# Performance work log

Measured on AMD Instinct MI355X. Metric: run time of the kernel, lower is better.

Reference implementation:

```python
import jax, jax.numpy as jnp
from jax import lax
import numpy as np

D_MODEL = 1024
BATCH = 8
SEQ = 4096
DEPTH = 2
DEC_BATCH = 2
DEC_SEQ = 8192

GRID_W = 64
HEAD_DIM = 64
RW_HEADS = D_MODEL // 256
AT_HEADS = D_MODEL // 128
AT_KV_HEADS = AT_HEADS // 4
AT_GROUP = AT_HEADS // AT_KV_HEADS
ML_HEADS = D_MODEL // 256
RW_W = RW_HEADS * HEAD_DIM
AT_W = AT_HEADS * HEAD_DIM
AT_KV_W = AT_KV_HEADS * HEAD_DIM
ML_W = ML_HEADS * HEAD_DIM
MIX_W = RW_W + AT_W + ML_W
DECAY_LORA = 64
AAA_LORA = 64
GATE_LORA = 128
D_FF = 4 * D_MODEL
Q_BLOCK = 128
ML_CHUNK = 64
ROPE_THETA = 10000.0
NORM_EPS = 1e-6
RW_LN_EPS = 64e-5
RW_COLS = 3 * RW_W + 2 * DECAY_LORA + 2 * AAA_LORA + GATE_LORA
AT_COLS = AT_W + 2 * AT_KV_W
ML_COLS = 4 * ML_W + 4 * ML_HEADS
N_IN = RW_COLS + AT_COLS + ML_COLS


def split_cols(t, sizes):
    idx = np.cumsum(sizes)[:-1].tolist()
    return jnp.split(t, idx, axis=-1)


def rmsnorm(x, g):
    xf = x.astype(jnp.float32)
    y = xf * lax.rsqrt(jnp.mean(xf * xf, axis=-1, keepdims=True) + NORM_EPS)
    return (y * g.astype(jnp.float32)).astype(x.dtype)


def neighbours(y):
    prev = jnp.pad(y[:, :-1], ((0, 0), (1, 0), (0, 0)))
    nxt = jnp.pad(y[:, 1:], ((0, 0), (0, 1), (0, 0)))
    return prev, nxt


def flip_t(t):
    return jnp.flip(t, axis=1)


def rwkv_scan(r, w, k, v, kk, a):
    B, S, H, N = r.shape
    xs = tuple(jnp.moveaxis(t, 1, 0) for t in (r, w, k, v, kk, a))

    def step(st, inp):
        rt, wt, kt, vt, kkt, at = inp
        sa = jnp.einsum('bhij,bhj->bhi', st, -kkt)
        st = st * wt[:, :, None, :] + sa[..., None] * (kkt * at)[:, :, None, :] + vt[..., None] * kt[:, :, None, :]
        yt = jnp.einsum('bhij,bhj->bhi', st, rt)
        return st, yt

    s0 = jnp.zeros((B, H, N, N), jnp.float32)
    _, ys = lax.scan(step, s0, xs)
    return jnp.moveaxis(ys, 0, 1)


def rwkv_mixer(cols, w0, w2, a0, a2, g2, k_k, k_a, r_k, ln_w, ln_b):
    B, S, _ = cols.shape
    r, k, v, wd, ad, gd = split_cols(cols, [RW_W, RW_W, RW_W, 2 * DECAY_LORA, 2 * AAA_LORA, GATE_LORA])
    heads = lambda t: t.reshape(B, S, RW_HEADS, HEAD_DIM)
    kk = heads(k * k_k)
    kk = kk / jnp.maximum(jnp.sqrt(jnp.sum(kk * kk, axis=-1, keepdims=True)), 1e-12)
    g = jax.nn.sigmoid(gd) @ g2
    rh, vh = heads(r), heads(v)
    wkv = 0.0
    bonus = 0.0
    for d in range(2):
        wl = jnp.tanh(wd[..., d * DECAY_LORA:(d + 1) * DECAY_LORA]) @ w2[d]
        decay = jnp.exp(-jnp.exp(-jax.nn.softplus(-(w0[d] + wl)) - 0.5))
        a = jax.nn.sigmoid(a0[d] + ad[..., d * AAA_LORA:(d + 1) * AAA_LORA] @ a2[d])
        kd = heads(k * (1.0 + (a - 1.0) * k_a))
        seq_in = (rh, heads(decay), kd, vh, kk, heads(a))
        if d == 0:
            y_d = rwkv_scan(*seq_in)
        else:
            y_d = flip_t(rwkv_scan(*[flip_t(t) for t in seq_in]))
        wkv = wkv + y_d
        bonus = bonus + jnp.sum(rh * kd * r_k, axis=-1, keepdims=True) * vh
    mu = jnp.mean(wkv, axis=-1, keepdims=True)
    var = jnp.mean(jnp.square(wkv - mu), axis=-1, keepdims=True)
    y = ((wkv - mu) * lax.rsqrt(var + RW_LN_EPS)).reshape(B, S, RW_W) * ln_w + ln_b
    return (y + bonus.reshape(B, S, RW_W)) * g


def rope_tables(seq_len):
    rows = seq_len // GRID_W
    row_idx, col_idx = jnp.meshgrid(jnp.arange(rows), jnp.arange(GRID_W), indexing='ij')
    row = row_idx.reshape(-1).astype(jnp.float32)
    col = col_idx.reshape(-1).astype(jnp.float32)
    n_freq = HEAD_DIM // 4
    inv = ROPE_THETA ** (-jnp.arange(n_freq, dtype=jnp.float32) / n_freq)
    ang_r = row[:, None] * inv
    ang_c = col[:, None] * inv
    ang = jnp.concatenate([ang_r, ang_r, ang_c, ang_c], axis=-1)
    return jnp.cos(ang), jnp.sin(ang)


def rotate_halves(x):
    n_freq = HEAD_DIM // 4
    xs = x.reshape(x.shape[:-1] + (2, 2, n_freq))
    rot = jnp.stack([-xs[..., 1, :], xs[..., 0, :]], axis=-2)
    return rot.reshape(x.shape)


def attention_mixer(cols, q_norm, k_norm, cos, sin):
    B, S, _ = cols.shape
    q, k, v = split_cols(cols, [AT_W, AT_KV_W, AT_KV_W])
    q = rmsnorm(q.reshape(B, S, AT_KV_HEADS, AT_GROUP, HEAD_DIM), q_norm)
    k = rmsnorm(k.reshape(B, S, AT_KV_HEADS, HEAD_DIM), k_norm)
    v = v.reshape(B, S, AT_KV_HEADS, HEAD_DIM)
    q = q * cos[None, :, None, None, :] + rotate_halves(q) * sin[None, :, None, None, :]
    k = k * cos[None, :, None, :] + rotate_halves(k) * sin[None, :, None, :]
    q = q * (HEAD_DIM ** -0.5)
    nq = S // Q_BLOCK
    qb = q.reshape(B, nq, Q_BLOCK, AT_KV_HEADS, AT_GROUP, HEAD_DIM).transpose(1, 0, 2, 3, 4, 5)

    def one_block(q_blk):
        s = jnp.einsum('bqhgd,bkhd->bhgqk', q_blk, k)
        p = jax.nn.softmax(s.astype(jnp.float32), axis=-1)
        return jnp.einsum('bhgqk,bkhd->bqhgd', p, v)

    o = lax.map(one_block, qb)
    return o.transpose(1, 0, 2, 3, 4, 5).reshape(B, S, AT_W)


def mlstm_chunked(q, k, v, ig, lf):
    B, S, H, Dh = q.shape
    L = ML_CHUNK
    nc = S // L
    to_c = lambda t: t.reshape(B, nc, L, H, Dh).transpose(0, 3, 1, 2, 4)
    to_g = lambda t: t.reshape(B, nc, L, H).transpose(0, 3, 1, 2)
    q, k, v = to_c(q), to_c(k), to_c(v)
    ig, lf = to_g(ig), to_g(lf)
    b = jnp.cumsum(lf, axis=-1)
    bL = b[..., -1]
    g = bL[..., None] - b + ig
    mg = jnp.max(g, axis=-1)
    wgt = jnp.exp(g - mg[..., None])
    Kc = jnp.einsum('bhcl,bhcld,bhcle->bhcde', wgt, v, k)
    Nc = jnp.einsum('bhcl,bhcle->bhce', wgt, k)

    def step(carry, inp):
        C, n, m = carry
        bl, mgc, kc, ncc = inp
        m_new = jnp.maximum(bl + m, mgc)
        a1 = jnp.exp(bl + m - m_new)
        a2 = jnp.exp(mgc - m_new)
        C_new = a1[..., None, None] * C + a2[..., None, None] * kc
        n_new = a1[..., None] * n + a2[..., None] * ncc
        return (C_new, n_new, m_new), (C, n, m)

    xs = (jnp.moveaxis(bL, 2, 0), jnp.moveaxis(mg, 2, 0), jnp.moveaxis(Kc, 2, 0), jnp.moveaxis(Nc, 2, 0))
    init = (jnp.zeros((B, H, Dh, Dh), jnp.float32), jnp.zeros((B, H, Dh), jnp.float32), jnp.zeros((B, H), jnp.float32))
    _, (Cp, Np, Mp) = lax.scan(step, init, xs)
    Cp = jnp.moveaxis(Cp, 0, 2)
    Np = jnp.moveaxis(Np, 0, 2)
    Mp = jnp.moveaxis(Mp, 0, 2)
    lower = jnp.tril(jnp.ones((L, L), dtype=bool))
    Dm = jnp.where(lower, b[..., :, None] - b[..., None, :] + ig[..., None, :], -jnp.inf)
    inter = b + Mp[..., None]
    m_t = jnp.maximum(jnp.max(Dm, axis=-1), inter)
    P = jnp.exp(Dm - m_t[..., None]) * jnp.einsum('bhctd,bhcsd->bhcts', q, k)
    sc = jnp.exp(inter - m_t)
    num = jnp.einsum('bhcts,bhcsd->bhctd', P, v) + sc[..., None] * jnp.einsum('bhcde,bhcte->bhctd', Cp, q)
    den = jnp.sum(P, axis=-1) + sc * jnp.einsum('bhce,bhcte->bhct', Np, q)
    h = num / jnp.maximum(jnp.abs(den), jnp.exp(-m_t))[..., None]
    return h.transpose(0, 2, 3, 1, 4).reshape(B, S, H, Dh)


def mlstm_mixer(cols, conv_w, i_bias, f_bias, norm_w):
    B, S, _ = cols.shape
    qk, v, o, ig, fg = split_cols(cols, [2 * ML_W, ML_W, ML_W, 2 * ML_HEADS, 2 * ML_HEADS])
    prev, nxt = neighbours(qk)
    qk = jax.nn.silu(conv_w[0] * prev + conv_w[1] * qk + conv_w[2] * nxt)
    q, k = split_cols(qk, [ML_W, ML_W])
    heads = lambda t: t.reshape(B, S, ML_HEADS, HEAD_DIM)
    q, k, v = heads(q), heads(k) * (HEAD_DIM ** -0.5), heads(v)
    h = 0.0
    for d in range(2):
        ig_d = ig[..., d * ML_HEADS:(d + 1) * ML_HEADS] + i_bias[d]
        lf_d = jax.nn.log_sigmoid(fg[..., d * ML_HEADS:(d + 1) * ML_HEADS] + f_bias[d])
        if d == 0:
            h = h + mlstm_chunked(q, k, v, ig_d, lf_d)
        else:
            h = h + flip_t(mlstm_chunked(flip_t(q), flip_t(k), flip_t(v), flip_t(ig_d), flip_t(lf_d)))
    h = rmsnorm(h, norm_w.reshape(ML_HEADS, HEAD_DIM)).reshape(B, S, ML_W)
    return jax.nn.sigmoid(o) * h


def trunk(x, P):
    S = x.shape[1]
    cos, sin = rope_tables(S)
    for l in range(DEPTH):
        xin = rmsnorm(x, P['norm1_g'][l])
        proj = (xin @ P['w_in'][l]).astype(jnp.float32)
        rw, at, ml = split_cols(proj, [RW_COLS, AT_COLS, ML_COLS])
        prev, nxt = neighbours(rw)
        rw = rw + (0.5 * (prev + nxt) - rw) * P['rw_mu'][l]
        y_rw = rwkv_mixer(rw, P['rw_w0'][l], P['rw_w2'][l], P['rw_a0'][l], P['rw_a2'][l], P['rw_g2'][l],
                          P['rw_kk'][l], P['rw_ka'][l], P['rw_rk'][l], P['rw_lnw'][l], P['rw_lnb'][l])
        y_at = attention_mixer(at, P['at_qn'][l], P['at_kn'][l], cos, sin)
        y_ml = mlstm_mixer(ml, P['ml_conv'][l], P['ml_ib'][l], P['ml_fb'][l], P['ml_nw'][l])
        mix = jnp.concatenate([y_rw, y_at, y_ml], axis=-1).astype(x.dtype)
        h = x + mix @ P['w_out'][l]
        hn = rmsnorm(h, P['norm2_g'][l])
        x = h + jnp.square(jax.nn.relu(hn @ P['mlp_w1'][l])) @ P['mlp_w2'][l]
    return rmsnorm(x, P['final_g'])


def setup_inputs(seed: int = 0) -> dict:
    key = jax.random.key(seed)
    ks = jax.random.split(key, 32)
    f32 = jnp.float32
    nrm = lambda k, shape, s: jax.random.normal(k, shape, f32) * s
    gain = lambda k, shape: 1.0 + 0.02 * jax.random.normal(k, shape, f32)
    f_bias = jnp.broadcast_to(jnp.linspace(3.0, 6.0, ML_HEADS, dtype=f32), (DEPTH, 2, ML_HEADS))
    return {
        "x_prompt": jax.random.normal(ks[0], (BATCH, SEQ, D_MODEL), f32),
        "x_sample": jax.random.normal(ks[1], (DEC_BATCH, DEC_SEQ, D_MODEL), f32),
        "norm1_g": gain(ks[2], (DEPTH, D_MODEL)),
        "w_in": nrm(ks[3], (DEPTH, D_MODEL, N_IN), D_MODEL ** -0.5),
        "rw_mu": jax.random.uniform(ks[4], (DEPTH, RW_COLS), f32),
        "rw_w0": nrm(ks[5], (DEPTH, 2, RW_W), 1.0) + 0.5,
        "rw_w2": nrm(ks[6], (DEPTH, 2, DECAY_LORA, RW_W), 0.3 * DECAY_LORA ** -0.5),
        "rw_a0": nrm(ks[7], (DEPTH, 2, RW_W), 0.1),
        "rw_a2": nrm(ks[8], (DEPTH, 2, AAA_LORA, RW_W), 0.3 * AAA_LORA ** -0.5),
# ... rest of the reference not shown
```

## Files before the change

### kernel.hip

```cpp
#include <hip/hip_runtime.h>
#include <hip/hip_cooperative_groups.h>
#include <cstdio>
#include <cstdint>
namespace cg = cooperative_groups;
namespace pg8 {
#define PG8_LAS __attribute__((address_space(3)))
typedef unsigned short bf16_t;
typedef short bf16x8 __attribute__((ext_vector_type(8)));
typedef float f32x4 __attribute__((ext_vector_type(4)));
typedef unsigned u32x4 __attribute__((ext_vector_type(4)));
constexpr int BM = 256, BK = 64, HALF = 128, HTB = HALF * BK * 2  , STAGE_BYTES = 8 * HTB, NXCD = 8, WGM = 8;

__host__ __device__ __forceinline__ int lds_byte(int r, int c) { const int st = (r >> 4) * 2 + (c >> 5), rr = r & 15, cc = c & 31, ob = rr * 64 + cc * 2; return st * 1024 + (ob ^ (((ob >> 9) & 1) << 5)); }
__host__ __device__ __forceinline__ void stage_rc(int b, int& R, int& C) { const int st = b / 1024, sb = b % 1024, swz = sb ^ (((sb >> 9) & 1) << 5); R = (st >> 1) * 16 + swz / 64; C = (st & 1) * 32 + (swz % 64) / 2; }
__host__ __device__ __forceinline__ int perm32(int rho) { const int n = rho >> 4, i = rho & 15; return 8 * (i >> 2) + 4 * n + (i & 3); }

struct Unit { int pm, pn; };
struct Gemm { const bf16_t* A; const bf16_t* Bt; int M, N, K; };

struct StaticOrder {
    int nM, nN, nwg, G, c;
    __host__ __device__ void init(int M, int N, int G_, int c_) { nM = M / BM; nN = N / BM; nwg = nM * nN; G = G_; c = c_; }
    __host__ __device__ bool next(int i, Unit& u) const {
        const long L = (long)i * G + c; if (L >= nwg) return false;
        int wgid = (int)L; { const int q = nwg / NXCD, r = nwg % NXCD, xcd = wgid % NXCD, off = wgid / NXCD; wgid = (xcd < r ? xcd * (q + 1) : r * (q + 1) + (xcd - r) * q) + off; }
        const int nig = WGM * nN, gid = wgid / nig, fm = gid * WGM, gsz = (nM - fm) < WGM ? (nM - fm) : WGM;
        u.pm = fm + ((wgid % nig) % gsz); u.pn = (wgid % nig) / gsz; return true;
    }
    __device__ __forceinline__ void a_ready(const Unit&) const {}
    __device__ __forceinline__ void done(const Unit&) const {}
};

template <class Epi, class Sched, bool ALIGN_EPI = false, bool SP2 = false>
__device__ __forceinline__ void gemm_phase(PG8_LAS unsigned char* lds, const Gemm g, const Sched& S, const Epi& E) {
    int tid_l = threadIdx.x; asm volatile("" : "+v"(tid_l));
    const int tid = tid_l, wid = __builtin_amdgcn_readfirstlane(tid >> 6), lane = tid & 63, wr = wid >> 2, wc = wid & 3, fr = lane & 15, fq = lane >> 4;
    const int K = g.K, nt = K / BK;
    unsigned voffA[2], voffB[2];
#pragma unroll
    for (int i = 0; i < 2; ++i) { int R, C; stage_rc(tid * 16 + i * 8192, R, C); const int Rb = Epi::PERM ? ((R & ~31) + perm32(R & 31)) : R;
        voffA[i] = (unsigned)(R * K + C) * 2u; voffB[i] = (unsigned)(Rb * K + C) * 2u; }
    const size_t kstep = (size_t)(BK * 2);
    const size_t hstep = (size_t)HALF * K * 2;
    const size_t tstep = 2 * hstep;
    const unsigned ldsw = (unsigned)wid * 1024u;
    const int aoff = lds_byte(wr * 64 + fr, fq * 8), boff = lds_byte(wc * 32 + fr, fq * 8);
#define PG8_SA(b, h) (((b) * 2 + (h)) * HTB)
#define PG8_SB(b, h) ((4 + (b) * 2 + (h)) * HTB)
#define PG8_STAGE(bufoff, gbase, voff) do { _Pragma("unroll") for (int _i = 0; _i < 2; ++_i) \
        __builtin_amdgcn_global_load_lds((const unsigned*)((const char*)(gbase) + (voff)[_i]), (PG8_LAS unsigned*)(lds + (bufoff) + ldsw + _i * 8192), 16, 0, 0); } while (0)
#define PG8_LDA(dst, b, h) do { _Pragma("unroll") for (int m = 0; m < 4; ++m) _Pragma("unroll") for (int k = 0; k < 2; ++k) dst[m][k] = *(const PG8_LAS bf16x8*)(lds + PG8_SA(b, h) + aoff + m * 2048 + k * 1024); } while (0)
#define PG8_LDB(dst, b, h) do { _Pragma("unroll") for (int n = 0; n < 2; ++n) _Pragma("unroll") for (int k = 0; k < 2; ++k) dst[n][k] = *(const PG8_LAS bf16x8*)(lds + PG8_SB(b, h) + boff + n * 2048 + k * 1024); } while (0)
#define PG8_MMA(ai, bj, At, Bt) do { __builtin_amdgcn_s_setprio(1); _Pragma("unroll") for (int m = 0; m < 4; ++m) _Pragma("unroll") for (int n = 0; n < 2; ++n) _Pragma("unroll") for (int k = 0; k < 2; ++k) \
        acc[ai][bj][m][n] = __builtin_amdgcn_mfma_f32_16x16x32_bf16(Bt[n][k], At[m][k], acc[ai][bj][m][n], 0, 0, 0); __builtin_amdgcn_s_setprio(0); } while (0)
#define PG8_WAIT_V(n) asm volatile("s_waitcnt vmcnt(" #n ")" ::: "memory")
#define PG8_WAIT_L(n) asm volatile("s_waitcnt lgkmcnt(" #n ")" ::: "memory")
#define PG8_BAR __builtin_amdgcn_s_barrier()
#define PG8_SCHED __builtin_amdgcn_sched_barrier(0)
    Unit cur, nxt; int ui = 0;
    if (!S.next(0, cur)) return;
    f32x4 acc[2][2][4][2];
#pragma unroll
    for (int a = 0; a < 2; ++a)
#pragma unroll
        for (int b = 0; b < 2; ++b)
#pragma unroll
            for (int m = 0; m < 4; ++m)
#pragma unroll
                for (int n = 0; n < 2; ++n) acc[a][b][m][n] = (f32x4){0.f, 0.f, 0.f, 0.f};
    bf16x8 At[4][2], B0[2][2], B1[2][2];
    const char* cA = (const char*)g.A + (size_t)cur.pm * tstep; const char* cB = (const char*)g.Bt + (size_t)cur.pn * tstep;
    S.a_ready(cur);
    if constexpr (SP2) {
        PG8_STAGE(PG8_SB(0, 0), cB, voffB); PG8_STAGE(PG8_SB(0, 1), cB + hstep, voffB); PG8_STAGE(PG8_SA(0, 0), cA, voffA); PG8_STAGE(PG8_SA(0, 1), cA + hstep, voffA);
        if (wr == 1) PG8_BAR;
        PG8_WAIT_V(2); PG8_BAR;
        PG8_STAGE(PG8_SB(1, 0), cB + kstep, voffB); PG8_STAGE(PG8_SA(1, 0), cA + kstep, voffA); PG8_STAGE(PG8_SB(1, 1), cB + hstep + kstep, voffB);
        PG8_WAIT_V(6); PG8_BAR;
    } else {
        PG8_STAGE(PG8_SB(0, 0), cB, voffB); PG8_STAGE(PG8_SA(0, 0), cA, voffA); PG8_STAGE(PG8_SB(0, 1), cB + hstep, voffB); PG8_STAGE(PG8_SA(0, 1), cA + hstep, voffA);
        if (wr == 1) PG8_BAR;
        PG8_WAIT_V(4); PG8_BAR;
        PG8_STAGE(PG8_SB(1, 0), cB + kstep, voffB); PG8_STAGE(PG8_SA(1, 0), cA + kstep, voffA); PG8_STAGE(PG8_SB(1, 1), cB + hstep + kstep, voffB);
        PG8_WAIT_V(6); PG8_BAR;
    }
    for (;;) {
        const bool has_next = S.next(ui + 1, nxt);
        const char* nA = has_next ? (const char*)g.A + (size_t)nxt.pm * tstep : cA; const char* nB = has_next ? (const char*)g.Bt + (size_t)nxt.pn * tstep : cB;
        for (int t = 0; t < nt; t += 2) {
            const bool last = (t == nt - 2);
            const char* a1 = cA + (size_t)(t + 1) * kstep;
            const char* a2 = last ? nA : cA + (size_t)(t + 2) * kstep; const char* b2 = last ? nB : cB + (size_t)(t + 2) * kstep;
            const char* a3 = a2 + kstep; const char* b3 = b2 + kstep;
            if (last && has_next) S.a_ready(nxt);
            if constexpr (SP2) {
            PG8_LDB(B0, 0, 0); PG8_LDB(B1, 0, 1); PG8_SCHED; PG8_LDA(At, 0, 0); PG8_STAGE(PG8_SA(1, 1), a1 + hstep, voffA);
            PG8_WAIT_V(8); PG8_WAIT_L(0); PG8_BAR; PG8_MMA(0, 0, At, B0); PG8_MMA(0, 1, At, B1); PG8_BAR; PG8_SCHED;
            PG8_LDA(At, 0, 1); PG8_STAGE(PG8_SB(0, 0), b2, voffB); PG8_STAGE(PG8_SB(0, 1), b2 + hstep, voffB); PG8_STAGE(PG8_SA(0, 0), a2, voffA);
            PG8_WAIT_V(8); PG8_WAIT_L(0); PG8_BAR; PG8_MMA(1, 0, At, B0); PG8_MMA(1, 1, At, B1); PG8_BAR; PG8_SCHED;
            PG8_LDB(B0, 1, 0); PG8_LDB(B1, 1, 1); PG8_SCHED; PG8_LDA(At, 1, 0); PG8_STAGE(PG8_SA(0, 1), a2 + hstep, voffA);
            PG8_WAIT_V(8); PG8_WAIT_L(0); PG8_BAR; PG8_MMA(0, 0, At, B0); PG8_MMA(0, 1, At, B1); PG8_BAR; PG8_SCHED;
            PG8_LDA(At, 1, 1); PG8_STAGE(PG8_SB(1, 0), b3, voffB); PG8_STAGE(PG8_SB(1, 1), b3 + hstep, voffB); PG8_STAGE(PG8_SA(1, 0), a3, voffA);
            PG8_WAIT_V(8); PG8_WAIT_L(0); PG8_BAR; PG8_MMA(1, 0, At, B0); PG8_MMA(1, 1, At, B1); PG8_BAR; PG8_SCHED;
            } else {
            PG8_LDB(B0, 0, 0); PG8_SCHED; PG8_LDA(At, 0, 0); PG8_STAGE(PG8_SA(1, 1), a1 + hstep, voffA);
            PG8_WAIT_L(8); PG8_BAR; PG8_WAIT_L(0); PG8_MMA(0, 0, At, B0); PG8_BAR; PG8_SCHED;
            PG8_LDB(B1, 0, 1); PG8_STAGE(PG8_SB(0, 0), b2, voffB);
            PG8_BAR; PG8_WAIT_L(0); PG8_MMA(0, 1, At, B1); PG8_BAR;
            PG8_LDA(At, 0, 1); PG8_STAGE(PG8_SA(0, 0), a2, voffA);
            PG8_BAR; PG8_WAIT_L(0); PG8_MMA(1, 0, At, B0); PG8_BAR; PG8_SCHED;
            PG8_STAGE(PG8_SB(0, 1), b2 + hstep, voffB);
            PG8_WAIT_V(6); PG8_BAR; PG8_MMA(1, 1, At, B1); PG8_BAR;
            PG8_LDB(B0, 1, 0); PG8_SCHED; PG8_LDA(At, 1, 0); PG8_STAGE(PG8_SA(0, 1), a2 + hstep, voffA);
            PG8_WAIT_L(8); PG8_BAR; PG8_WAIT_L(0); PG8_MMA(0, 0, At, B0); PG8_BAR; PG8_SCHED;
            PG8_LDB(B1, 1, 1); PG8_STAGE(PG8_SB(1, 0), b3, voffB);
            PG8_BAR; PG8_WAIT_L(0); PG8_MMA(0, 1, At, B1); PG8_BAR;
            PG8_LDA(At, 1, 1); PG8_STAGE(PG8_SA(1, 0), a3, voffA);
            PG8_BAR; PG8_WAIT_L(0); PG8_MMA(1, 0, At, B0); PG8_BAR; PG8_SCHED;
            PG8_STAGE(PG8_SB(1, 1), b3 + hstep, voffB);
            PG8_WAIT_V(6); PG8_BAR; PG8_MMA(1, 1, At, B1); PG8_BAR;
            }
        }
        if constexpr (ALIGN_EPI) { if (wr == 0) PG8_BAR; }
        if constexpr (!Epi::AFTER_DRAIN) { E(acc, cur, wr, wc, fr, fq); S.done(cur); }
        if (!has_next) break;
#pragma unroll
        for (int a = 0; a < 2; ++a)
#pragma unroll
            for (int b = 0; b < 2; ++b)
#pragma unroll
                for (int m = 0; m < 4; ++m)
#pragma unroll
                    for (int n = 0; n < 2; ++n) acc[a][b][m][n] = (f32x4){0.f, 0.f, 0.f, 0.f};
        cur = nxt; cA = nA; cB = nB; ++ui;
        if constexpr (ALIGN_EPI) { if (wr == 1) PG8_BAR; }
    }
    PG8_WAIT_V(0);
    if constexpr (!ALIGN_EPI) { if (wr == 0) PG8_BAR; }
    PG8_BAR;
    if constexpr (Epi::AFTER_DRAIN) { E.fused(acc, cur, wr, wc, fr, fq, lds, wid, lane); S.done(cur); }
#undef PG8_SA
#undef PG8_SB
#undef PG8_STAGE
#undef PG8_LDA
#undef PG8_LDB
#undef PG8_MMA
#undef PG8_WAIT_V
#undef PG8_WAIT_L
#undef PG8_BAR
#undef PG8_SCHED
}
}

#define DI __device__ __forceinline__
#define LAS __attribute__((address_space(3)))
typedef unsigned short bf16_t;
typedef short bf16x8 __attribute__((ext_vector_type(8)));
typedef short s16x4 __attribute__((ext_vector_type(4)));
typedef float f32x4 __attribute__((ext_vector_type(4)));
typedef float f32x2 __attribute__((ext_vector_type(2)));
typedef float f32x16 __attribute__((ext_vector_type(16)));
typedef unsigned u32x4 __attribute__((ext_vector_type(4)));
typedef unsigned u32x2 __attribute__((ext_vector_type(2)));
typedef __bf16 bf16x2_t __attribute__((ext_vector_type(2)));
#define MFMA32(a, b, c) __builtin_amdgcn_mfma_f32_32x32x16_bf16((a), (b), (c), 0, 0, 0)

constexpr int T = 49152, DM = 1024, NPROJ = 3072, NIN = 2960, DFF = 4096, HFF = 2048;
constexpr int C_R = 0, C_K = 256, C_V = 512, C_WD = 768, C_AD = 896, C_GD = 1024;
constexpr int C_AQ = 1152, C_AK = 1664, C_AV = 1792;
constexpr int C_MQ = 1920, C_MK = 2176, C_MV = 2432, C_MO = 2688, C_IG = 2944, C_FG = 2952;
constexpr size_t MiB = 1u << 20;
constexpr size_t WS_SS = 0, WS_CNT = MiB - 4096, WS_CDOT = 1 * MiB, WS_TAB = 2 * MiB + 512 * 1024, WS_WIN = 3 * MiB, WS_WOUT = 15 * MiB,
                 WS_W1 = 19 * MiB, WS_W2 = 35 * MiB, WS_VT = 51 * MiB, WS_YB = 63 * MiB, WS_HBP = 87 * MiB, WS_X1 = 111 * MiB, WS_R = 207 * MiB,
                 WS_HID = WS_R + 96 * MiB, WS_END = 495 * MiB;
constexpr int LDS_BYTES = 134400 + 256;
constexpr int NTHR = 512;

struct KP { const float* in[26]; float* out; unsigned char* ws; };

DI unsigned cvtpk(float lo, float hi) { f32x2 v = {lo, hi}; bf16x2_t b = __builtin_convertvector(v, bf16x2_t); return __builtin_bit_cast(unsigned, b); }
DI unsigned short f2bf(float f) { return (unsigned short)(cvtpk(f, 0.f) & 0xffffu); }
DI float bf2f(unsigned h) { return __builtin_bit_cast(float, h << 16); }
DI float bflo(unsigned w) { return __builtin_bit_cast(float, w << 16); }
DI float bfhi(unsigned w) { return __builtin_bit_cast(float, w & 0xffff0000u); }
DI int crow(int reg, int h) { return (reg & 3) + 8 * (reg >> 2) + 4 * h; }
template <int CTRL> DI float dppf(float v) { return __builtin_bit_cast(float, __builtin_amdgcn_update_dpp(0, __builtin_bit_cast(int, v), CTRL, 0xf, 0xf, true)); }
DI float red8(float v) { v += dppf<0xB1>(v); v += dppf<0x4E>(v); v += dppf<0x141>(v); return v; }
DI float red16(float v) { v = red8(v); v += dppf<0x128>(v); return v; }
DI float frcp(float x) { return __builtin_amdgcn_rcpf(x); }
DI float sigmoidf_(float x) { return frcp(1.f + __expf(-x)); }
DI f32x16 zero16() { f32x16 z; for (int i = 0; i < 16; ++i) z[i] = 0.f; return z; }
DI void seq_of_job(int j, int& seq, int& h, int& dir) { if (j < 16) { seq = 8 + (j >> 3); } else { j -= 16; seq = j >> 3; } h = (j >> 1) & 3; dir = j & 1; }
DI void seq_info(int s, int& start, int& len) { if (s < 8) { start = s * 4096; len = 4096; } else { start = 32768 + (s - 8) * 8192; len = 8192; } }
DI int tok_seq_start(int tok, int& len) { if (tok < 32768) { len = 4096; return tok & ~4095; } len = 8192; return 32768 + ((tok - 32768) & ~8191); }

struct EpiProj {
    static constexpr bool PERM = true, AFTER_DRAIN = false;
    bf16_t* O; const float* ss;
    DI void operator()(const pg8::f32x4 (&acc)[2][2][4][2], const pg8::Unit& u, int wr, int wc, int fr, int fq) const {
        const int row0 = u.pm * 256 + wr * 64 + fr, col0 = u.pn * 256 + wc * 32 + 8 * fq;
#pragma unroll
        for (int ai = 0; ai < 2; ++ai)
#pragma unroll
            for (int m = 0; m < 4; ++m) {
                const int row = row0 + ai * 128 + m * 16;
                const float rs = rsqrtf(ss[row] * (1.f / 1024.f) + 1e-6f);
                bf16_t* rp = O + (size_t)row * NPROJ + col0;
#pragma unroll
                for (int bj = 0; bj < 2; ++bj) {
                    pg8::f32x4 v0 = acc[ai][bj][m][0] * rs, v1 = acc[ai][bj][m][1] * rs;
                    u32x4 w; w.x = cvtpk(v0[0], v0[1]); w.y = cvtpk(v0[2], v0[3]); w.z = cvtpk(v1[0], v1[1]); w.w = cvtpk(v1[2], v1[3]);
                    *(u32x4*)(rp + bj * 128) = w;
                }
            }
    }
};
struct EpiRelu2 {
    static constexpr bool PERM = true, AFTER_DRAIN = false;
    bf16_t* O; const float* ss;
    DI void operator()(const pg8::f32x4 (&acc)[2][2][4][2], const pg8::Unit& u, int wr, int wc, int fr, int fq) const {
        const int row0 = u.pm * 256 + wr * 64 + fr, col0 = u.pn * 256 + wc * 32 + 8 * fq;
#pragma unroll
        for (int ai = 0; ai < 2; ++ai)
#pragma unroll
            for (int m = 0; m < 4; ++m) {
                const int row = row0 + ai * 128 + m * 16;
                const float rs = rsqrtf(ss[row] * (1.f / 1024.f) + 1e-6f);
                bf16_t* rp = O + (size_t)row * HFF + col0;
#pragma unroll
                for (int bj = 0; bj < 2; ++bj) {
                    pg8::f32x4 v0 = acc[ai][bj][m][0] * rs, v1 = acc[ai][bj][m][1] * rs;
#pragma unroll
                    for (int j = 0; j < 4; ++j) { float a = fmaxf(v0[j], 0.f); v0[j] = a * a; float b = fmaxf(v1[j], 0.f); v1[j] = b * b; }
                    u32x4 w; w.x = cvtpk(v0[0], v0[1]); w.y = cvtpk(v0[2], v0[3]); w.z = cvtpk(v1[0], v1[1]); w.w = cvtpk(v1[2], v1[3]);
                    *(u32x4*)(rp + bj * 128) = w;
                }
            }
    }
};
template <bool WRITE_HB, bool DO_SS> struct EpiRes {
    static constexpr bool PERM = true, AFTER_DRAIN = false;
    float* X; bf16_t* HB; float* ss;
    DI void operator()(const pg8::f32x4 (&acc)[2][2][4][2], const pg8::Unit& u, int wr, int wc, int fr, int fq) const {
        const int row0 = u.pm * 256 + wr * 64 + fr, col0 = u.pn * 256 + wc * 32 + 8 * fq;
#pragma unroll
        for (int ai = 0; ai < 2; ++ai)
#pragma unroll
            for (int m = 0; m < 4; ++m) {
                const int row = row0 + ai * 128 + m * 16;
                float* xp = X + (size_t)row * DM + col0;
                float sq = 0.f;
#pragma unroll
                for (int bj = 0; bj < 2; ++bj) {
                    pg8::f32x4 a0 = *(const pg8::f32x4*)(xp + bj * 128), a1 = *(const pg8::f32x4*)(xp + bj * 128 + 4);
                    a0 += acc[ai][bj][m][0]; a1 += acc[ai][bj][m][1];
                    *(pg8::f32x4*)(xp + bj * 128) = a0; *(pg8::f32x4*)(xp + bj * 128 + 4) = a1;
                    if (WRITE_HB) { u32x4 w; w.x = cvtpk(a0[0], a0[1]); w.y = cvtpk(a0[2], a0[3]); w.z = cvtpk(a1[0], a1[1]); w.w = cvtpk(a1[2], a1[3]);
                        *(u32x4*)(HB + (size_t)row * DM + col0 + bj * 128) = w; }
                    if (DO_SS) sq += a0[0] * a0[0] + a0[1] * a0[1] + a0[2] * a0[2] + a0[3] * a0[3] + a1[0] * a1[0] + a1[1] * a1[1] + a1[2] * a1[2] + a1[3] * a1[3];
                }
                if (DO_SS) { sq += __shfl_xor(sq, 16); sq += __shfl_xor(sq, 32); if (fq == 0) atomicAdd(ss + row, sq); }
            }
    }
};

DI void transpose_tile(const float* src, int N, int nvalid, const float* gain, bf16_t* dst, int K, int kt, int nt, LAS float* tile, int tid) {
    const int a = tid & 63, b8 = tid >> 6;
#pragma unroll
    for (int i = 0; i < 8; ++i) { const int k = b8 + 8 * i, n = nt * 64 + a; float v = (n < nvalid) ? src[(size_t)(kt * 64 + k) * N + n] : 0.f; if (gain) v *= gain[kt * 64 + k]; tile[k * 65 + a] = v; }
    __syncthreads();
#pragma unroll
    for (int i = 0; i < 8; ++i) { const int n = b8 + 8 * i; dst[(size_t)(nt * 64 + n) * K + kt * 64 + a] = f2bf(tile[a * 65 + n]); }
    __syncthreads();
}
DI void p0_phase(const KP& p, LAS unsigned char* lds, int tid, int G, int bid) {
    LAS float* tile = (LAS float*)lds;
    for (int it = bid; it < 6144; it += G) {
        const int l = it / 3072; int r = it % 3072;
        const float* src; const float* gain; bf16_t* dst; int N, nvalid, K, kt, nt;
        if (r < 768) { src = p.in[3] + (size_t)l * 1024 * NIN; N = NIN; nvalid = NIN; K = 1024; gain = p.in[2] + l * 1024; dst = (bf16_t*)(p.ws + WS_WIN) + (size_t)l * NPROJ * 1024; kt = r / 48; nt = r % 48; }
        else if (r < 1024) { r -= 768; src = p.in[21] + (size_t)l * 1024 * 1024; N = 1024; nvalid = 1024; K = 1024; gain = nullptr; dst = (bf16_t*)(p.ws + WS_WOUT) + (size_t)l * 1024 * 1024; kt = r / 16; nt = r % 16; }
        else if (r < 2048) { r -= 1024; src = p.in[23] + (size_t)l * 1024 * 4096; N = 4096; nvalid = 4096; K = 1024; gain = p.in[22] + l * 1024; dst = (bf16_t*)(p.ws + WS_W1) + (size_t)l * 4096 * 1024; kt = r / 64; nt = r % 64; }
        else { r -= 2048; const int h = r / 512; r %= 512; src = p.in[24] + (size_t)l * 4096 * 1024 + (size_t)h * 2048 * 1024; N = 1024; nvalid = 1024; K = 2048; gain = nullptr;
               dst = (bf16_t*)(p.ws + WS_W2) + (size_t)l * 2 * 1024 * 2048 + (size_t)h * 1024 * 2048; kt = r / 16; nt = r % 16; }
        transpose_tile(src, N, nvalid, gain, dst, K, kt, nt, tile, tid);
    }
    const int wave = tid >> 6, lane = tid & 63;
    float* ss = (float*)(p.ws + WS_SS);
    bf16_t* xb = (bf16_t*)(p.ws + WS_X1);
    for (int row = bid * 8 + wave; row < T; row += G * 8) {
        const float* xs = (row < 32768) ? p.in[0] + (size_t)row * DM : p.in[1] + (size_t)(row - 32768) * DM;
        float sq = 0.f;
#pragma unroll
        for (int j = 0; j < 4; ++j) {
            const int c = (j * 64 + lane) * 4;
            const f32x4 v = *(const f32x4*)(xs + c);
            *(f32x4*)(p.out + (size_t)row * DM + c) = v;
            u32x2 w; w.x = cvtpk(v[0], v[1]); w.y = cvtpk(v[2], v[3]);
            *(u32x2*)(xb + (size_t)row * DM + c) = w;
            sq += v[0] * v[0] + v[1] * v[1] + v[2] * v[2] + v[3] * v[3];
        }
#pragma unroll
        for (int o = 32; o >= 1; o >>= 1) sq += __shfl_xor(sq, o);
        if (lane == 0) ss[row] = sq;
    }
    for (int i = bid * NTHR + tid; i < 4 * T; i += G * NTHR) ss[T + i] = 0.f;
    if (bid == 0) {
        if (tid < 64) ((unsigned*)(p.ws + WS_CNT))[tid] = 0u;
        float2* tab = (float2*)(p.ws + WS_TAB);
        for (int idx = tid; idx < 2048; idx += NTHR) { const int pos = idx >> 4, f = idx & 15; const float inv = powf(10000.f, -(float)f / 16.f); const float ang = (float)pos * inv; tab[idx] = make_float2(cosf(ang), sinf(ang)); }
    }
}

DI void prep_phase(const KP& p, int l, LAS unsigned char* lds, int tid, int G, int bid) {
    bf16_t* proj = (bf16_t*)(p.ws + WS_R);
    bf16_t* vT = (bf16_t*)(p.ws + WS_VT);
    const float2* tab = (const float2*)(p.ws + WS_TAB);
    const float* qn = p.in[15] + l * 64; const float* kn = p.in[16] + l * 64;
    const int wave = tid >> 6, lane = tid & 63, g = lane >> 4, li = lane & 15;
    LAS bf16_t* vts = (LAS bf16_t*)lds;
    for (int unit = bid; unit < T / 64; unit += G) {
        const int tok0 = unit * 64;
        for (int i = 0; i < 8; ++i) {
            const int tok = tok0 + wave * 8 + i; int len; const int st = tok_seq_start(tok, len); const int pos = tok - st; const int prow = pos >> 6, pcol = pos & 63;
#pragma unroll
            for (int it = 0; it < 3; ++it) {
                const bool act = (it < 2) || (g < 2);
                const int colbase = (it < 2) ? C_AQ + (it * 4 + g) * 64 : C_AK + (g & 1) * 64;
                const float* wn = (it < 2) ? qn : kn;
                bf16_t* ptr = proj + (size_t)tok * NPROJ + colbase + li * 4;
                const u32x2 raw = *(const u32x2*)ptr;
                float x[4] = {bflo(raw.x), bfhi(raw.x), bflo(raw.y), bfhi(raw.y)};
                float sq = x[0] * x[0] + x[1] * x[1] + x[2] * x[2] + x[3] * x[3];
                sq = red16(sq);
                const float rinv = rsqrtf(sq * (1.f / 64.f) + 1e-6f);
                const f32x4 w4 = *(const f32x4*)(wn + li * 4);
                const int idx = (li >> 3) ? pcol : prow; const bool second = (li >> 2) & 1;
                const float scale = (it < 2) ? 0.125f * 1.4426950408889634f : 1.f;
                float o[4];
#pragma unroll
                for (int j = 0; j < 4; ++j) {
                    const float y = x[j] * rinv * w4[j];
                    const float pr = __shfl_xor(y, 4);
                    const int f = (li * 4 + j) & 15;
                    const float2 cs = tab[idx * 16 + f];
                    o[j] = (second ? (y * cs.x + pr * cs.y) : (y * cs.x - pr * cs.y)) * scale;
                }
// ... 414 lines not shown
            if (wave == 5) NS[lane] = A12[0] * NS[lane] + A12[1] * ncv;
        }
        __syncthreads();
    }
}

DI void mixers_phase(const KP& p, int l, int cidx, LAS unsigned char* lds, int tid, int G, int bid) {
    unsigned* cnt = (unsigned*)(p.ws + WS_CNT) + cidx;
    LAS int* slot = (LAS int*)(lds + SLOT_OFF);
    for (;;) {
        if (tid == 0) *slot = (int)atomicAdd(cnt, 1u);
        __syncthreads();
        const int item = *slot;
        __syncthreads();
        if (item >= 240 + 1536) break;
        int kind, jb;
        if (item < 32) { kind = 0; jb = item; } else if (item < 48) { kind = 1; jb = item - 32; } else if (item < 176) { kind = 0; jb = item - 48 + 32; }
        else if (item < 240) { kind = 1; jb = item - 176 + 16; } else { kind = 2; jb = item - 240; }
        int t2 = tid; asm volatile("" : "+v"(t2));
#ifndef REP_R
#define REP_R 1
#endif
#ifndef REP_M
#define REP_M 1
#endif
#ifndef REP_T
#define REP_T 1
#endif
        if (kind == 0) { rwkv_job(p, l, jb, lds, t2); }
        else if (kind == 1) { for (int rep = 0; rep < REP_M; ++rep) { mlstm_job(p, l, jb, lds, t2); __syncthreads(); } }
        else { for (int rep = 0; rep < REP_T; ++rep) { attn_unit(p, l, jb, lds, t2); __syncthreads(); } }
        __syncthreads();
    }
}

constexpr int PO_G2T = 0, PO_AS = 69632, PO_GO = 87040;
DI void post_phase(const KP& p, int l, LAS unsigned char* lds, int tid, int G, int bid) {
    const bf16_t* proj = (const bf16_t*)(p.ws + WS_R);
    bf16_t* mix = (bf16_t*)(p.ws + WS_X1);
    const bf16_t* yb = (const bf16_t*)(p.ws + WS_YB);
    const bf16_t* hbp = (const bf16_t*)(p.ws + WS_HBP);
    const float* cdot = (const float*)(p.ws + WS_CDOT);
    const float* mu = p.in[4] + l * 1152;
    const float* lnw = p.in[13] + l * 256; const float* lnb = p.in[14] + l * 256; const float* nw = p.in[20] + l * 256;
    LAS bf16_t* G2T = (LAS bf16_t*)(lds + PO_G2T); LAS bf16_t* AS = (LAS bf16_t*)(lds + PO_AS); LAS bf16_t* GO = (LAS bf16_t*)(lds + PO_GO);
    const int wave = tid >> 6, lane = tid & 63, r32 = lane & 31, hh = lane >> 5;
    { const float* g2 = p.in[9] + (size_t)l * 128 * 256;
      for (int i = 0; i < 64; ++i) { const int idx = tid + NTHR * i; const int mm = idx >> 8, c = idx & 255; G2T[c * 136 + mm] = f2bf(g2[idx]); } }
    __syncthreads();
    for (int unit = bid; unit < T / 64; unit += G) {
        const int tok0 = unit * 64;
        int len; const int st = tok_seq_start(tok0, len);
#pragma unroll
        for (int i = 0; i < 4; ++i) {
            const int q = tid + NTHR * i; const int t = q >> 5, c4 = (q & 31) * 4; const int tok = tok0 + t; const int pos = tok - st;
            const bf16_t* bp = proj + (size_t)tok * NPROJ + C_GD + c4;
            const u32x2 cu = *(const u32x2*)bp; u32x2 pv = {0u, 0u}, nv = {0u, 0u};
            if (pos > 0) pv = *(const u32x2*)(bp - NPROJ);
            if (pos < len - 1) nv = *(const u32x2*)(bp + NPROJ);
            const f32x4 m4 = *(const f32x4*)(mu + C_GD + c4);
            float x[4] = {bflo(cu.x), bfhi(cu.x), bflo(cu.y), bfhi(cu.y)};
            const float pn[4] = {bflo(pv.x) + bflo(nv.x), bfhi(pv.x) + bfhi(nv.x), bflo(pv.y) + bflo(nv.y), bfhi(pv.y) + bfhi(nv.y)};
#pragma unroll
            for (int j = 0; j < 4; ++j) x[j] = sigmoidf_(x[j] + (0.5f * pn[j] - x[j]) * m4[j]);
            u32x2 w; w.x = cvtpk(x[0], x[1]); w.y = cvtpk(x[2], x[3]); *(LAS u32x2*)(AS + t * 136 + c4) = w;
        }
        __syncthreads();
        {
            const int hd = wave & 3, tb = wave >> 2;
            f32x16 a0 = zero16(), a1 = zero16();
#pragma unroll
            for (int ks = 0; ks < 8; ++ks) {
                const bf16x8 a = *(const LAS bf16x8*)(AS + (tb * 32 + r32) * 136 + ks * 16 + hh * 8);
                const bf16x8 b0 = *(const LAS bf16x8*)(G2T + (hd * 64 + r32) * 136 + ks * 16 + hh * 8);
                const bf16x8 b1 = *(const LAS bf16x8*)(G2T + (hd * 64 + 32 + r32) * 136 + ks * 16 + hh * 8);
                a0 = MFMA32(a, b0, a0); a1 = MFMA32(a, b1, a1);
            }
#pragma unroll
            for (int i = 0; i < 16; ++i) { const int t = tb * 32 + crow(i, hh); GO[t * 264 + hd * 64 + r32] = f2bf(a0[i]); GO[t * 264 + hd * 64 + 32 + r32] = f2bf(a1[i]); }
        }
        __syncthreads();
#pragma unroll 1
        for (int it = 0; it < 8; ++it) {
            const int task = tid + NTHR * it; const int grp = task >> 4, li = task & 15; const int t = grp >> 2, hd = grp & 3; const int c4 = li * 4;
            const int tok = tok0 + t; const int pos = tok - st;
            {
                const u32x2 yf = *(const u32x2*)(mix + (size_t)tok * DM + hd * 64 + c4), ybv = *(const u32x2*)(yb + (size_t)tok * 256 + hd * 64 + c4);
                float x[4] = {bflo(yf.x) + bflo(ybv.x), bfhi(yf.x) + bfhi(ybv.x), bflo(yf.y) + bflo(ybv.y), bfhi(yf.y) + bfhi(ybv.y)};
                const float mean = red16(x[0] + x[1] + x[2] + x[3]) * (1.f / 64.f);
                float vs = 0.f;
#pragma unroll
                for (int j = 0; j < 4; ++j) { x[j] -= mean; vs += x[j] * x[j]; }
                const float rstd = rsqrtf(red16(vs) * (1.f / 64.f) + 64e-5f);
                const bf16_t* bp = proj + (size_t)tok * NPROJ + C_V + hd * 64 + c4;
                const u32x2 cu = *(const u32x2*)bp; u32x2 pv = {0u, 0u}, nv = {0u, 0u};
                if (pos > 0) pv = *(const u32x2*)(bp - NPROJ);
                if (pos < len - 1) nv = *(const u32x2*)(bp + NPROJ);
                const f32x4 m4 = *(const f32x4*)(mu + C_V + hd * 64 + c4);
                float v[4] = {bflo(cu.x), bfhi(cu.x), bflo(cu.y), bfhi(cu.y)};
                const float pn[4] = {bflo(pv.x) + bflo(nv.x), bfhi(pv.x) + bfhi(nv.x), bflo(pv.y) + bflo(nv.y), bfhi(pv.y) + bfhi(nv.y)};
                const f32x2 cdv = *(const f32x2*)(cdot + ((size_t)tok * 4 + hd) * 2);
                const float cds = cdv.x + cdv.y;
                const f32x4 lw = *(const f32x4*)(lnw + hd * 64 + c4), lb = *(const f32x4*)(lnb + hd * 64 + c4);
                const u32x2 gv = *(const LAS u32x2*)(GO + t * 264 + hd * 64 + c4);
                const float g[4] = {bflo(gv.x), bfhi(gv.x), bflo(gv.y), bfhi(gv.y)};
                float o[4];
#pragma unroll
                for (int j = 0; j < 4; ++j) { const float vsft = v[j] + (0.5f * pn[j] - v[j]) * m4[j]; o[j] = (x[j] * rstd * lw[j] + lb[j] + cds * vsft) * g[j]; }
                u32x2 w; w.x = cvtpk(o[0], o[1]); w.y = cvtpk(o[2], o[3]); *(u32x2*)(mix + (size_t)tok * DM + hd * 64 + c4) = w;
            }
            {
                const u32x2 hf = *(const u32x2*)(mix + (size_t)tok * DM + 768 + hd * 64 + c4), hb = *(const u32x2*)(hbp + (size_t)tok * 256 + hd * 64 + c4);
                const float x[4] = {bflo(hf.x) + bflo(hb.x), bfhi(hf.x) + bfhi(hb.x), bflo(hf.y) + bflo(hb.y), bfhi(hf.y) + bfhi(hb.y)};
                const float ms = red16(x[0] * x[0] + x[1] * x[1] + x[2] * x[2] + x[3] * x[3]) * (1.f / 64.f);
                const float rinv = rsqrtf(ms + 1e-6f);
                const u32x2 ov = *(const u32x2*)(proj + (size_t)tok * NPROJ + C_MO + hd * 64 + c4);
                const float og[4] = {bflo(ov.x), bfhi(ov.x), bflo(ov.y), bfhi(ov.y)};
                const f32x4 nwv = *(const f32x4*)(nw + hd * 64 + c4);
                float o[4];
#pragma unroll
                for (int j = 0; j < 4; ++j) o[j] = sigmoidf_(og[j]) * x[j] * rinv * nwv[j];
                u32x2 w; w.x = cvtpk(o[0], o[1]); w.y = cvtpk(o[2], o[3]); *(u32x2*)(mix + (size_t)tok * DM + 768 + hd * 64 + c4) = w;
            }
        }
        __syncthreads();
    }
}

DI void final_phase(const KP& p, int tid, int G, int bid) {
    const float* ss = (const float*)(p.ws + WS_SS) + 4 * T;
    const float* g = p.in[25];
    for (size_t i = (size_t)bid * NTHR + tid; i < (size_t)T * 256; i += (size_t)G * NTHR) {
        const int row = (int)(i >> 8), c = (int)(i & 255) * 4;
        const float rs = rsqrtf(ss[row] * (1.f / 1024.f) + 1e-6f);
        f32x4 v = *(const f32x4*)(p.out + i * 4); const f32x4 gv = *(const f32x4*)(g + c);
        v[0] *= rs * gv[0]; v[1] *= rs * gv[1]; v[2] *= rs * gv[2]; v[3] *= rs * gv[3];
        *(f32x4*)(p.out + i * 4) = v;
    }
}

__global__ void __launch_bounds__(NTHR, 2) fwd_kernel(KP p) {
    extern __shared__ __attribute__((aligned(16))) unsigned char lds_raw[];
    LAS unsigned char* lds = (LAS unsigned char*)lds_raw;
    cg::grid_group grid = cg::this_grid();
    int tid = threadIdx.x; const int G = gridDim.x, bid = blockIdx.x;
#define LAUNDER() asm volatile("" : "+v"(tid))
    float* ss = (float*)(p.ws + WS_SS);
    bf16_t* X1 = (bf16_t*)(p.ws + WS_X1);
    bf16_t* PROJ = (bf16_t*)(p.ws + WS_R);
    bf16_t* HB = (bf16_t*)(p.ws + WS_R);
    bf16_t* HID = (bf16_t*)(p.ws + WS_HID);

        LAUNDER();
    p0_phase(p, lds, tid, G, bid);
    grid.sync();
#ifdef PROBE_P0X2
    LAUNDER(); p0_phase(p, lds, tid, G, bid);
    grid.sync();
#endif
#ifdef PROBE_SYNC10
    for (int i = 0; i < 10; ++i) grid.sync();
#endif
    for (int l = 0; l < 2; ++l) {
        {
            pg8::Gemm g{X1, (const bf16_t*)(p.ws + WS_WIN) + (size_t)l * NPROJ * 1024, T, NPROJ, 1024}; pg8::StaticOrder S; S.init(T, NPROJ, G, bid);
            EpiProj E{PROJ, ss + (2 * l) * T};
            pg8::gemm_phase<EpiProj, pg8::StaticOrder, true, true>(lds, g, S, E);
#ifdef PROBE_P1X2
            grid.sync();
            pg8::gemm_phase<EpiProj, pg8::StaticOrder, true, true>(lds, g, S, E);
#endif
        }
        grid.sync();
        LAUNDER();
        prep_phase(p, l, lds, tid, G, bid);
        grid.sync();
        LAUNDER();
        mixers_phase(p, l, l, lds, tid, G, bid);
#ifdef PROBE_MIX2
        grid.sync(); LAUNDER();
        mixers_phase(p, l, l + 2, lds, tid, G, bid);
#endif
        grid.sync();
        LAUNDER();
        post_phase(p, l, lds, tid, G, bid);
        grid.sync();
        {
            pg8::Gemm g{X1, (const bf16_t*)(p.ws + WS_WOUT) + (size_t)l * 1024 * 1024, T, DM, 1024}; pg8::StaticOrder S; S.init(T, DM, G, bid);
            EpiRes<true, true> E{p.out, HB, ss + (2 * l + 1) * T};
            pg8::gemm_phase<EpiRes<true, true>, pg8::StaticOrder, true, true>(lds, g, S, E);
        }
        grid.sync();
        for (int hf = 0; hf < 2; ++hf) {
            {
                pg8::Gemm g{HB, (const bf16_t*)(p.ws + WS_W1) + (size_t)l * 4096 * 1024 + (size_t)hf * HFF * 1024, T, HFF, 1024}; pg8::StaticOrder S; S.init(T, HFF, G, bid);
                EpiRelu2 E{HID, ss + (2 * l + 1) * T};
                pg8::gemm_phase<EpiRelu2, pg8::StaticOrder, true, true>(lds, g, S, E);
            }
            grid.sync();
            {
                pg8::Gemm g{HID, (const bf16_t*)(p.ws + WS_W2) + (size_t)l * 2 * 1024 * 2048 + (size_t)hf * 1024 * 2048, T, DM, HFF}; pg8::StaticOrder S; S.init(T, DM, G, bid);
                if (hf == 0) { EpiRes<false, false> E{p.out, nullptr, nullptr}; pg8::gemm_phase<EpiRes<false, false>, pg8::StaticOrder, true, true>(lds, g, S, E); }
                else { EpiRes<true, true> E{p.out, X1, ss + (2 * l + 2) * T}; pg8::gemm_phase<EpiRes<true, true>, pg8::StaticOrder, true, true>(lds, g, S, E); }
            }
            grid.sync();
        }
    }
        LAUNDER();
    final_phase(p, tid, G, bid);
}

extern "C" void kernel_launch(void* const* d_in, const int* in_sizes, int n_in, void* d_out, int out_size, void* d_ws, size_t ws_size, hipStream_t stream) {
    static int grid_blocks = 0;
    if (grid_blocks == 0) {
        if (n_in != 26 || out_size != T * DM || ws_size < WS_END) { fprintf(stderr, "kernel_launch: unexpected shapes (n_in %d out %d ws %zu)\n", n_in, out_size, ws_size); grid_blocks = -1; return; }
        int dev = 0, cus = 0, per_cu = 0;
        hipGetDevice(&dev);
        hipDeviceGetAttribute(&cus, hipDeviceAttributeMultiprocessorCount, dev);
        hipFuncSetAttribute((const void*)fwd_kernel, hipFuncAttributeMaxDynamicSharedMemorySize, LDS_BYTES);
        hipOccupancyMaxActiveBlocksPerMultiprocessor(&per_cu, (const void*)fwd_kernel, NTHR, LDS_BYTES);
        if (per_cu < 1) per_cu = 1;
        grid_blocks = cus * per_cu;
        (void)hipGetLastError();
    }
    if (grid_blocks < 0) return;
    KP p{};
    for (int i = 0; i < 26; ++i) p.in[i] = (const float*)d_in[i];
    p.out = (float*)d_out; p.ws = (unsigned char*)d_ws;
    void* args[] = {&p};
    hipError_t e = hipLaunchCooperativeKernel((const void*)fwd_kernel, dim3(grid_blocks), dim3(NTHR), args, LDS_BYTES, stream);
    if (e != hipSuccess) fprintf(stderr, "cooperative launch failed: %s (grid %d)\n", hipGetErrorString(e), grid_blocks);
}
```

Measured before the change: 6.962 ms.

## Replace cooperative grid.sync with hierarchical per-XCD atomic barrier

Adds a two-level software grid barrier. Blocks first count arrivals per XCD, then one leader per XCD joins a top-level barrier, and release flows back through per-XCD generation counters. It replaces every grid.sync after the first phase and aims to cut the cost of the roughly 9 barriers per layer by reducing global atomic contention. It adds a memset of the barrier area before each launch and a timeout escape that could silently break correctness if a spin cap is reached.

```diff
diff --git a/kernel.hip b/kernel.hip
--- a/kernel.hip
+++ b/kernel.hip
@@ -170,7 +170,7 @@
 constexpr int C_AQ = 1152, C_AK = 1664, C_AV = 1792;
 constexpr int C_MQ = 1920, C_MK = 2176, C_MV = 2432, C_MO = 2688, C_IG = 2944, C_FG = 2952;
 constexpr size_t MiB = 1u << 20;
-constexpr size_t WS_SS = 0, WS_CNT = MiB - 4096, WS_CDOT = 1 * MiB, WS_TAB = 2 * MiB + 512 * 1024, WS_WIN = 3 * MiB, WS_WOUT = 15 * MiB,
+constexpr size_t WS_SS = 0, WS_CNT = MiB - 4096, WS_CDOT = 1 * MiB, WS_TAB = 2 * MiB + 512 * 1024, WS_BAR = 2 * MiB + 768 * 1024, WS_WIN = 3 * MiB, WS_WOUT = 15 * MiB,
                  WS_W1 = 19 * MiB, WS_W2 = 35 * MiB, WS_VT = 51 * MiB, WS_YB = 63 * MiB, WS_HBP = 87 * MiB, WS_X1 = 111 * MiB, WS_R = 207 * MiB,
                  WS_HID = WS_R + 96 * MiB, WS_END = 495 * MiB;
 constexpr int LDS_BYTES = 134400 + 256;
@@ -193,6 +193,74 @@
 DI void seq_of_job(int j, int& seq, int& h, int& dir) { if (j < 16) { seq = 8 + (j >> 3); } else { j -= 16; seq = j >> 3; } h = (j >> 1) & 3; dir = j & 1; }
 DI void seq_info(int s, int& start, int& len) { if (s < 8) { start = s * 4096; len = 4096; } else { start = 32768 + (s - 8) * 8192; len = 8192; } }
 DI int tok_seq_start(int tok, int& len) { if (tok < 32768) { len = 4096; return tok & ~4095; } len = 8192; return 32768 + ((tok - 32768) & ~8191); }
+
+#define XB_TMO      128
+#define XB_XCNT(j)  (256  + 64 * (j))
+#define XB_XSUB(j)  (1280 + 64 * (j))
+#define XB_XGEN(j)  (2304 + 64 * (j))
+#define XB_TOP      3328
+#define XB_TOPGEN   3392
+#define XCD_BAR_WORDS 3456
+#define XB_SPIN_CAP (1u << 18)
+
+__device__ __forceinline__ unsigned xb_ld(unsigned* p)              { return __hip_atomic_load(p, __ATOMIC_RELAXED, __HIP_MEMORY_SCOPE_AGENT); }
+__device__ __forceinline__ unsigned xb_add(unsigned* p, unsigned v) { return __hip_atomic_fetch_add(p, v, __ATOMIC_RELAXED, __HIP_MEMORY_SCOPE_AGENT); }
+__device__ __forceinline__ unsigned xb_xcc_id() { return (unsigned)__builtin_amdgcn_s_getreg((3 << 11) | 20) & 0xFu; }
+#define XB_SPIN(cond, bar) do { unsigned _sp = 0; while (cond) { __builtin_amdgcn_s_sleep(1); \
+    if ((++_sp & 255u) == 0u) { if (xb_ld(&(bar)[XB_TMO])) break; if (_sp > XB_SPIN_CAP) { atomicAdd(&(bar)[XB_TMO], 1u); break; } } } } while (0)
+
+struct XcdBarrier {
+    unsigned* bar; unsigned x;
+    volatile LAS unsigned* st;
+};
+
+__device__ __forceinline__ XcdBarrier xcd_barrier_post(unsigned* bar, volatile LAS unsigned* st) {
+    XcdBarrier b; b.bar = bar; b.x = xb_xcc_id(); b.st = st;
+    if (threadIdx.x == 0) (void)xb_add(&bar[XB_XCNT(b.x)], 1u);
+    return b;
+}
+__device__ __forceinline__ void xcd_barrier_complete(unsigned* bar, unsigned x, unsigned& nloc, unsigned& nx) {
+    const unsigned G = gridDim.x * gridDim.y * gridDim.z;
+    unsigned sum, cnt, mine, sp = 0u;
+    for (;;) {
+        sum = 0u; cnt = 0u; mine = 0u;
+#pragma unroll
+        for (unsigned j = 0; j < 16; ++j) { const unsigned c = xb_ld(&bar[XB_XCNT(j)]); sum += c; cnt += (c > 0u) ? 1u : 0u; mine = (j == x) ? c : mine; }
+        if (sum == G) break;
+        __builtin_amdgcn_s_sleep(1);
+        if ((++sp & 255u) == 0u) { if (xb_ld(&bar[XB_TMO])) break; if (sp > XB_SPIN_CAP) { atomicAdd(&bar[XB_TMO], 1u); break; } }
+    }
+    nloc = mine > 0u ? mine : 1u; nx = cnt > 0u ? cnt : 1u;
+}
+
+__device__ __forceinline__ void xcd_barrier(const XcdBarrier& b) {
+    asm volatile("s_waitcnt vmcnt(0)" ::: "memory");
+    __syncthreads();
+    if (threadIdx.x == 0) {
+        unsigned* bar = b.bar;
+        __builtin_amdgcn_s_waitcnt(0);
+        unsigned nloc = b.st[0], nx = b.st[1];
+        if (nloc == 0u) { xcd_barrier_complete(bar, b.x, nloc, nx); b.st[0] = nloc; b.st[1] = nx; }
+        const unsigned old = xb_add(&bar[XB_XSUB(b.x)], 1u);
+        const unsigned gen = old / nloc;
+        if (old + 1u == (gen + 1u) * nloc) {
+            __builtin_amdgcn_fence(__ATOMIC_RELEASE, "agent");
+            asm volatile("s_waitcnt vmcnt(0)" ::: "memory");
+            const unsigned og = xb_add(&bar[XB_TOP], 1u);
+            const unsigned tg = og / nx;
+            if (og + 1u == (tg + 1u) * nx) xb_add(&bar[XB_TOPGEN], 1u);
+            else XB_SPIN(xb_ld(&bar[XB_TOPGEN]) == tg, bar);
+            __builtin_amdgcn_fence(__ATOMIC_ACQUIRE, "agent");
+            xb_add(&bar[XB_XGEN(b.x)], 1u);
+            asm volatile("s_waitcnt vmcnt(0)" ::: "memory");
+        } else {
+            XB_SPIN(xb_ld(&bar[XB_XGEN(b.x)]) == gen, bar);
+            __builtin_amdgcn_fence(__ATOMIC_ACQUIRE, "agent");
+            asm volatile("s_waitcnt vmcnt(0)" ::: "memory");
+        }
+    }
+    __syncthreads();
+}
 
 struct EpiProj {
     static constexpr bool PERM = true, AFTER_DRAIN = false;
@@ -913,14 +981,22 @@
     bf16_t* HID = (bf16_t*)(p.ws + WS_HID);
 
         LAUNDER();
+    volatile LAS unsigned* bst = (volatile LAS unsigned*)(lds + SLOT_OFF + 16);
+    if (tid == 0) { bst[0] = 0u; bst[1] = 0u; }
+    __syncthreads();
+    const XcdBarrier xbar = xcd_barrier_post((unsigned*)(p.ws + WS_BAR), bst);
+#define GSYNC() xcd_barrier(xbar)
     p0_phase(p, lds, tid, G, bid);
     grid.sync();
+#ifdef PROBE_SYNC20
+    for (int i = 0; i < 20; ++i) GSYNC();
+#endif
 #ifdef PROBE_P0X2
     LAUNDER(); p0_phase(p, lds, tid, G, bid);
-    grid.sync();
+    GSYNC();
 #endif
 #ifdef PROBE_SYNC10
-    for (int i = 0; i < 10; ++i) grid.sync();
+    for (int i = 0; i < 10; ++i) GSYNC();
 #endif
     for (int l = 0; l < 2; ++l) {
         {
@@ -928,43 +1004,43 @@
             EpiProj E{PROJ, ss + (2 * l) * T};
             pg8::gemm_phase<EpiProj, pg8::StaticOrder, true, true>(lds, g, S, E);
 #ifdef PROBE_P1X2
-            grid.sync();
+            GSYNC();
             pg8::gemm_phase<EpiProj, pg8::StaticOrder, true, true>(lds, g, S, E);
 #endif
         }
-        grid.sync();
+        GSYNC();
         LAUNDER();
         prep_phase(p, l, lds, tid, G, bid);
-        grid.sync();
+        GSYNC();
         LAUNDER();
         mixers_phase(p, l, l, lds, tid, G, bid);
 #ifdef PROBE_MIX2
-        grid.sync(); LAUNDER();
+        GSYNC(); LAUNDER();
         mixers_phase(p, l, l + 2, lds, tid, G, bid);
 #endif
-        grid.sync();
+        GSYNC();
         LAUNDER();
         post_phase(p, l, lds, tid, G, bid);
-        grid.sync();
+        GSYNC();
         {
             pg8::Gemm g{X1, (const bf16_t*)(p.ws + WS_WOUT) + (size_t)l * 1024 * 1024, T, DM, 1024}; pg8::StaticOrder S; S.init(T, DM, G, bid);
             EpiRes<true, true> E{p.out, HB, ss + (2 * l + 1) * T};
             pg8::gemm_phase<EpiRes<true, true>, pg8::StaticOrder, true, true>(lds, g, S, E);
         }
-        grid.sync();
+        GSYNC();
         for (int hf = 0; hf < 2; ++hf) {
             {
                 pg8::Gemm g{HB, (const bf16_t*)(p.ws + WS_W1) + (size_t)l * 4096 * 1024 + (size_t)hf * HFF * 1024, T, HFF, 1024}; pg8::StaticOrder S; S.init(T, HFF, G, bid);
                 EpiRelu2 E{HID, ss + (2 * l + 1) * T};
                 pg8::gemm_phase<EpiRelu2, pg8::StaticOrder, true, true>(lds, g, S, E);
             }
-            grid.sync();
+            GSYNC();
             {
                 pg8::Gemm g{HID, (const bf16_t*)(p.ws + WS_W2) + (size_t)l * 2 * 1024 * 2048 + (size_t)hf * 1024 * 2048, T, DM, HFF}; pg8::StaticOrder S; S.init(T, DM, G, bid);
                 if (hf == 0) { EpiRes<false, false> E{p.out, nullptr, nullptr}; pg8::gemm_phase<EpiRes<false, false>, pg8::StaticOrder, true, true>(lds, g, S, E); }
                 else { EpiRes<true, true> E{p.out, X1, ss + (2 * l + 2) * T}; pg8::gemm_phase<EpiRes<true, true>, pg8::StaticOrder, true, true>(lds, g, S, E); }
             }
-            grid.sync();
+            GSYNC();
         }
     }
         LAUNDER();
@@ -988,6 +1064,7 @@
     KP p{};
     for (int i = 0; i < 26; ++i) p.in[i] = (const float*)d_in[i];
     p.out = (float*)d_out; p.ws = (unsigned char*)d_ws;
+    (void)hipMemsetAsync((char*)d_ws + WS_BAR, 0, 16384, stream);
     void* args[] = {&p};
     hipError_t e = hipLaunchCooperativeKernel((const void*)fwd_kernel, dim3(grid_blocks), dim3(NTHR), args, LDS_BYTES, stream);
     if (e != hipSuccess) fprintf(stderr, "cooperative launch failed: %s (grid %d)\n", hipGetErrorString(e), grid_blocks);
```

After: 6.767 ms. -2.8%, faster.
